# Kernel optimization log

Hardware: AMD Instinct MI355X
Metric: run time of the kernel (lower is better)

## Reference

```python
"""Hybrid decoder trunk with parallel head groups (Hymba-style integration).

Each layer: RMSNorm -> ONE combined input projection whose columns are split
between two head groups that read the same normalised input:
  group A (512 ch, 8 channel blocks): width-4 causal depthwise conv -> RG-LRU
    (Griffin) with block-diagonal recurrence / input gates, times SiLU gate path;
  group B (512 ch, 4 heads x 128): HGRN2 gated linear recurrence with state
    expansion (per-head 128x128 state, layer lower-bounded forget gate), chunkwise
    form, RMSNorm over head dim times SiLU output gate.
Group outputs are concatenated -> ONE output projection -> residual add.
Then a Gemma-3n style per-layer input embedding p[l] is projected to D_MODEL,
scaled by a sigmoid gate from the (normalised) residual stream and added.
Final RMSNorm.

Inputs:  x (BATCH, SEQ, D_MODEL) f32, p (DEPTH, BATCH, SEQ, 256) f32, weights.
Output:  (BATCH, SEQ, D_MODEL).
"""
import jax, jax.numpy as jnp
from jax import lax

D_MODEL = 1024
BATCH = 8
SEQ = 4096
DEPTH = 1

PLE_DIM = 256
D_RG = D_MODEL // 2
RG_BLOCKS = 8
RG_BLOCK = D_RG // RG_BLOCKS
CONV_WIDTH = 4
RG_C = 8.0
D_HG = D_MODEL // 2
HG_HEAD_DIM = 128
HG_HEADS = D_HG // HG_HEAD_DIM
HG_CHUNK = 64
D_MIX = D_RG + D_HG
D_IN = 2 * D_RG + 4 * D_HG
EPS = 1e-6


def rms_norm(x, w):
    xf = x.astype(jnp.float32)
    y = xf * lax.rsqrt(jnp.mean(xf * xf, axis=-1, keepdims=True) + EPS)
    return (y * w.astype(jnp.float32)).astype(x.dtype)


def causal_depthwise_conv(x, w, b):
    T = x.shape[1]
    xp = jnp.pad(x, ((0, 0), (CONV_WIDTH - 1, 0), (0, 0)))
    y = b
    for j in range(CONV_WIDTH):
        y = y + xp[:, j:j + T] * w[j]
    return y


def rg_lru(x, wa, ba, wx, bx, lam):
    B, T, _ = x.shape
    xf = x.astype(jnp.float32)
    xb = xf.reshape(B, T, RG_BLOCKS, RG_BLOCK)
    r = jax.nn.sigmoid(jnp.einsum('btgi,gij->btgj', xb, wa.astype(jnp.float32)).reshape(B, T, D_RG) + ba)
    i = jax.nn.sigmoid(jnp.einsum('btgi,gij->btgj', xb, wx.astype(jnp.float32)).reshape(B, T, D_RG) + bx)
    log_a = -RG_C * r * jax.nn.softplus(-lam.astype(jnp.float32))
    a = jnp.exp(log_a)
    mult = jnp.sqrt(-jnp.expm1(2.0 * log_a))
    mult = jnp.where(jnp.arange(T)[None, :, None] == 0, 1.0, mult)
    u = mult * (i * xf)

    def combine(left, right):
        a_l, b_l = left
        a_r, b_r = right
        return a_l * a_r, a_r * b_l + b_r

    _, h = lax.associative_scan(combine, (a, u), axis=1)
    return h.astype(x.dtype)


def gla_chunked(q, k, logf, v):
    B, T, H, K = q.shape
    V = v.shape[-1]
    C = HG_CHUNK
    N = T // C

    def chunks(t):
        return t.reshape(B, N, C, H, t.shape[-1]).transpose(0, 3, 1, 2, 4)

    q, k, logf, v = chunks(q), chunks(k), chunks(logf), chunks(v)
    b = jnp.cumsum(logf, axis=3)
    b_last = b[:, :, :, -1:, :]
    qe = q * jnp.exp(b)
    ke = k * jnp.exp(-b)
    scores = jnp.einsum('bhnck,bhnsk->bhncs', qe, ke)
    causal = jnp.tril(jnp.ones((C, C), dtype=bool))
    scores = jnp.where(causal, scores, 0.0)
    o_intra = jnp.einsum('bhncs,bhnsv->bhncv', scores, v)

    kd = k * jnp.exp(b_last - b)
    dS = jnp.einsum('bhnsk,bhnsv->bhnkv', kd, v)
    decay = jnp.exp(b_last[:, :, :, 0, :])

    def step(S, inp):
        d, ds = inp
        return d[..., None] * S + ds, S

    S0 = jnp.zeros((B, H, K, V), jnp.float32)
    _, S_prev = lax.scan(step, S0, (jnp.moveaxis(decay, 2, 0), jnp.moveaxis(dS, 2, 0)))
    o_inter = jnp.einsum('bhnck,nbhkv->bhncv', qe, S_prev)
    o = o_intra + o_inter
    return o.transpose(0, 2, 3, 1, 4).reshape(B, T, H, V)


def hgrn2_branch(q, fz, iv, g, lb, norm_w):
    B, T, _ = q.shape
    qf, fzf, ivf, gf = (t.astype(jnp.float32) for t in (q, fz, iv, g))
    lb = lb.astype(jnp.float32)
    f = lb + (1.0 - lb) * jax.nn.sigmoid(fzf)
    logf = jnp.log(f)
    k = (1.0 - lb) * jax.nn.sigmoid(-fzf)
    qs = jax.nn.silu(qf) * (HG_HEAD_DIM ** -0.5)
    heads = lambda t: t.reshape(B, T, HG_HEADS, HG_HEAD_DIM)
    o = gla_chunked(heads(qs), heads(k), heads(logf), heads(ivf))
    o = o * lax.rsqrt(jnp.mean(o * o, axis=-1, keepdims=True) + EPS) * norm_w.astype(jnp.float32)
    o = o.reshape(B, T, D_HG) * jax.nn.silu(gf)
    return o.astype(q.dtype)


def setup_inputs(seed: int = 0) -> dict:
    key = jax.random.key(seed)
    ks = jax.random.split(key, 20)
    f32 = jnp.float32
    nrm = lambda k, shape, scale: scale * jax.random.normal(k, shape, f32)
    u = jax.random.uniform(ks[10], (DEPTH, D_RG), f32, minval=0.9, maxval=0.999)
    s = u ** (1.0 / RG_C)
    rg_lambda = jnp.log(s) - jnp.log1p(-s)
    return {
        "x": jax.random.normal(ks[0], (BATCH, SEQ, D_MODEL), f32),
        "p": jax.random.normal(ks[1], (DEPTH, BATCH, SEQ, PLE_DIM), f32),
        "norm_mix_w": 1.0 + nrm(ks[2], (DEPTH, D_MODEL), 0.1),
        "w_in": nrm(ks[3], (DEPTH, D_MODEL, D_IN), D_MODEL ** -0.5),
        "conv_w": nrm(ks[4], (DEPTH, CONV_WIDTH, D_RG), CONV_WIDTH ** -0.5),
        "conv_b": nrm(ks[5], (DEPTH, D_RG), 0.01),
        "rg_wa": nrm(ks[6], (DEPTH, RG_BLOCKS, RG_BLOCK, RG_BLOCK), RG_BLOCK ** -0.5),
        "rg_ba": nrm(ks[7], (DEPTH, D_RG), 0.1),
        "rg_wx": nrm(ks[8], (DEPTH, RG_BLOCKS, RG_BLOCK, RG_BLOCK), RG_BLOCK ** -0.5),
        "rg_bx": nrm(ks[9], (DEPTH, D_RG), 0.1),
        "rg_lambda": rg_lambda,
        "hg_lb": nrm(ks[11], (DEPTH + 1, D_HG), 0.1),
        "hg_norm_w": 1.0 + nrm(ks[12], (DEPTH, HG_HEAD_DIM), 0.1),
        "w_out": nrm(ks[13], (DEPTH, D_MIX, D_MODEL), D_MIX ** -0.5),
        "ple_norm_w": 1.0 + nrm(ks[14], (DEPTH, D_MODEL), 0.1),
        "w_ple_gate": nrm(ks[15], (DEPTH, D_MODEL, D_MODEL), D_MODEL ** -0.5),
        "b_ple_gate": nrm(ks[16], (DEPTH, D_MODEL), 0.1),
        "w_ple_proj": nrm(ks[17], (DEPTH, PLE_DIM, D_MODEL), PLE_DIM ** -0.5),
        "final_norm_w": 1.0 + nrm(ks[18], (D_MODEL,), 0.1),
    }


def reference(x, p, norm_mix_w, w_in, conv_w, conv_b, rg_wa, rg_ba, rg_wx, rg_bx,
              rg_lambda, hg_lb, hg_norm_w, w_out, ple_norm_w, w_ple_gate, b_ple_gate,
              w_ple_proj, final_norm_w):
    lb_all = jnp.cumsum(jax.nn.softmax(hg_lb.astype(jnp.float32), axis=0), axis=0)
    split_at = [D_RG, 2 * D_RG, 2 * D_RG + D_HG, 2 * D_RG + 2 * D_HG, 2 * D_RG + 3 * D_HG]
    h = x
    for l in range(DEPTH):
        u = rms_norm(h, norm_mix_w[l])
        proj = u @ w_in[l]
        xa, ga, qb, fb, ib, gb = jnp.split(proj, split_at, axis=-1)
        xa = causal_depthwise_conv(xa, conv_w[l], conv_b[l])
        ya = rg_lru(xa, rg_wa[l], rg_ba[l], rg_wx[l], rg_bx[l], rg_lambda[l]) * jax.nn.silu(ga)
        yb = hgrn2_branch(qb, fb, ib, gb, lb_all[l], hg_norm_w[l])
        h = h + jnp.concatenate([ya, yb], axis=-1) @ w_out[l]
        gate = jax.nn.sigmoid(rms_norm(h, ple_norm_w[l]) @ w_ple_gate[l] + b_ple_gate[l])
        h = h + gate * (p[l] @ w_ple_proj[l])
    return rms_norm(h, final_norm_w)
```

## Files before the change

### kernel.hip

```cpp
#include <hip/hip_runtime.h>
#include <hip/hip_cooperative_groups.h>
#include <cstdio>
namespace cg = cooperative_groups;

#ifndef N_LAUNCHES
#define N_LAUNCHES 1
#endif

#define REP_G1 1
#define REP_P0 1
#define REP_SYNC 0
#define REP_G2 1
#define REP_G3 1
#define REP_G4 1
#define REP_H 1
#define REP_R 1
#ifndef CONC_BF16
#define CONC_BF16 false
#endif
#ifndef CONC_H
#define CONC_H true
#endif
#ifndef CONC_GATE
#define CONC_GATE true
// ... 194 lines not shown
            const char* a1 = cA + (size_t)(t + 1) * kstep;
            const char* a2 = last ? nA : cA + (size_t)(t + 2) * kstep; const char* b2 = last ? nB : cB + (size_t)(t + 2) * kstep;
            const char* a3 = a2 + kstep; const char* b3 = b2 + kstep;
            PG8_LDB(B0, 0, 0); PG8_SCHED; PG8_LDA(At, 0, 0); PG8_STAGE(PG8_SA(1, 1), a1 + hstep, voffA);
            PG8_WAIT_L(8); PG8_BAR; PG8_WAIT_L(0); PG8_MMA(0, 0, At, B0); PG8_BAR; PG8_SCHED;
            PG8_LDB(B1, 0, 1); PG8_STAGE(PG8_SB(0, 0), b2, voffB);
            PG8_BAR; PG8_WAIT_L(0); PG8_MMA(0, 1, At, B1); PG8_BAR;
            PG8_LDA(At, 0, 1); PG8_STAGE(PG8_SA(0, 0), a2, voffA);
            PG8_BAR; PG8_WAIT_L(0); PG8_MMA(1, 0, At, B0); PG8_BAR; PG8_SCHED;
            PG8_STAGE(PG8_SB(0, 1), b2 + hstep, voffB);
            PG8_WAIT_V(6); PG8_BAR; PG8_MMA(1, 1, At, B1); PG8_BAR;
            PG8_LDB(B0, 1, 0); PG8_SCHED; PG8_LDA(At, 1, 0); PG8_STAGE(PG8_SA(0, 1), a2 + hstep, voffA);
            PG8_WAIT_L(8); PG8_BAR; PG8_WAIT_L(0); PG8_MMA(0, 0, At, B0); PG8_BAR; PG8_SCHED;
            PG8_LDB(B1, 1, 1); PG8_STAGE(PG8_SB(1, 0), b3, voffB);
            PG8_BAR; PG8_WAIT_L(0); PG8_MMA(0, 1, At, B1); PG8_BAR;
            PG8_LDA(At, 1, 1); PG8_STAGE(PG8_SA(1, 0), a3, voffA);
            PG8_BAR; PG8_WAIT_L(0); PG8_MMA(1, 0, At, B0); PG8_BAR; PG8_SCHED;
            PG8_STAGE(PG8_SB(1, 1), b3 + hstep, voffB);
            PG8_WAIT_V(6); PG8_BAR; PG8_MMA(1, 1, At, B1); PG8_BAR;
        }
        if (Epi::CONC && wr == 0) PG8_BAR;
        E(acc, cur, wr, wc, fr, fq);
        if (Epi::CONC && wr == 1) PG8_BAR;
        if (!has_next) break;
#pragma unroll
        for (int a = 0; a < 2; ++a)
#pragma unroll
            for (int b = 0; b < 2; ++b)
#pragma unroll
                for (int m = 0; m < 4; ++m)
#pragma unroll
                    for (int n = 0; n < 2; ++n) acc[a][b][m][n] = (f32x4){0.f, 0.f, 0.f, 0.f};
        cur = nxt; cA = nA; cB = nB; ++ui;
    }
    PG8_WAIT_V(0);
    if (wr == 0) PG8_BAR;
    PG8_BAR;
#undef PG8_SA
#undef PG8_SB
#undef PG8_STAGE
#undef PG8_LDA
#undef PG8_LDB
#undef PG8_MMA
#undef PG8_WAIT_V
#undef PG8_WAIT_L
#undef PG8_BAR
#undef PG8_SCHED
}
}

DI void p0_prologue(const Args& a, LAS unsigned char* lds) {
    const int tid = threadIdx.x, lane = tid & 63, wave = __builtin_amdgcn_readfirstlane(tid >> 6);
    const int gtid = blockIdx.x * 512 + tid, gsz = gridDim.x * 512;
    const int gw = blockIdx.x * 8 + wave, nw = gridDim.x * 8;
    float* rss = (float*)(a.ws + WS_RSS1);
    for (int i = gtid; i < 2 * M_; i += gsz) rss[i] = 0.f;
    {
        LAS float* tile = (LAS float*)(lds + wave * 16640);
        for (int tix = gw; tix < 1344; tix += nw) {
            const float* W; const float* sc; bf16_t* O; int K, N, kt, nt;
            if (tix < 768) { W = a.in[3]; sc = a.in[2]; O = (bf16_t*)(a.ws + WS_WIN); K = 1024; N = 3072; kt = tix / 48; nt = tix % 48; }
            else if (tix < 1024) { const int t = tix - 768; W = a.in[13]; sc = nullptr; O = (bf16_t*)(a.ws + WS_WOUT); K = 1024; N = 1024; kt = t / 16; nt = t % 16; }
            else if (tix < 1280) { const int t = tix - 1024; W = a.in[15]; sc = a.in[14]; O = (bf16_t*)(a.ws + WS_WG); K = 1024; N = 1024; kt = t / 16; nt = t % 16; }
            else { const int t = tix - 1280; W = a.in[17]; sc = nullptr; O = (bf16_t*)(a.ws + WS_WP); K = 256; N = 1024; kt = t / 16; nt = t % 16; }
            const int r = lane >> 4, c4 = lane & 15;
            f32x4 v[16];
#pragma unroll
            for (int i = 0; i < 16; ++i) v[i] = *(const f32x4*)(W + (size_t)(kt * 64 + 4 * i + r) * N + nt * 64 + 4 * c4);
#pragma unroll
            for (int i = 0; i < 16; ++i) { const int kl = 4 * i + r; const float sv = sc ? sc[kt * 64 + kl] : 1.0f;
#pragma unroll
                for (int j = 0; j < 4; ++j) tile[kl * 65 + 4 * c4 + j] = v[i][j] * sv; }
#pragma unroll
            for (int it = 0; it < 8; ++it) { const int n = 8 * it + (lane >> 3), kq = lane & 7; float t8[8];
#pragma unroll
                for (int i = 0; i < 8; ++i) t8[i] = tile[(8 * kq + i) * 65 + n];
                u32x4 o; o.x = pk_bf16(t8[0], t8[1]); o.y = pk_bf16(t8[2], t8[3]); o.z = pk_bf16(t8[4], t8[5]); o.w = pk_bf16(t8[6], t8[7]);
                *(u32x4*)(O + (size_t)(nt * 64 + n) * K + kt * 64 + 8 * kq) = o; }
        }
    }
    {
        bf16_t* wrg = (bf16_t*)(a.ws + WS_WRG);
        for (int i = gtid; i < 65536; i += gsz) { const int mat = i >> 15, g = (i >> 12) & 7, j = (i >> 6) & 63, ii = i & 63;
            const float* src = mat ? a.in[8] : a.in[6]; wrg[i] = f2bf(src[(g * 64 + ii) * 64 + j]); }
    }
    {
        for (int row = 2 * gw; row < M_; row += 2 * nw) {
            const f32x4* xr = (const f32x4*)(a.in[0] + (size_t)row * D_);
            f32x4 v[8]; float ss0 = 0.f, ss1 = 0.f;
#pragma unroll
            for (int i = 0; i < 8; ++i) v[i] = __builtin_nontemporal_load(xr + lane + 64 * i);
#pragma unroll
            for (int i = 0; i < 4; ++i) { ss0 += (v[i][0] * v[i][0] + v[i][1] * v[i][1]) + (v[i][2] * v[i][2] + v[i][3] * v[i][3]); ss1 += (v[4 + i][0] * v[4 + i][0] + v[4 + i][1] * v[4 + i][1]) + (v[4 + i][2] * v[4 + i][2] + v[4 + i][3] * v[4 + i][3]); }
#pragma unroll
            for (int o = 1; o < 64; o <<= 1) { ss0 += __shfl_xor(ss0, o); ss1 += __shfl_xor(ss1, o); }
            const float r0 = rsqrtf(ss0 * (1.0f / 1024.0f) + EPS_), r1 = rsqrtf(ss1 * (1.0f / 1024.0f) + EPS_);
            if (lane == 0) { float* rsx = (float*)(a.ws + WS_RSX); rsx[row] = sqrtf(ss0 * (1.0f / 1024.0f) + EPS_); rsx[row + 1] = sqrtf(ss1 * (1.0f / 1024.0f) + EPS_); }
            u32x2* ur = (u32x2*)(a.ws + WS_U + (size_t)row * 2048);
#pragma unroll
            for (int i = 0; i < 8; ++i) { const float rr = (i < 4) ? r0 : r1; u32x2 o; o.x = pk_bf16(v[i][0] * rr, v[i][1] * rr); o.y = pk_bf16(v[i][2] * rr, v[i][3] * rr); ur[lane + 64 * i] = o; }
        }
    }
}

constexpr int HG_QE = 0, HG_KE = 17408, HG_KDT = 34816, HG_VT = 53248, HG_SB = 71680, HG_P = 106496, HG_OB = 115712, HG_TOT = 133120, HG_DEC = 137216, HG_PART = 137728;
#define MFMA32(a, b, c) __builtin_amdgcn_mfma_f32_32x32x16_bf16((a), (b), (c), 0, 0, 0)
#define MFMA16(a, b, c) __builtin_amdgcn_mfma_f32_16x16x32_bf16((a), (b), (c), 0, 0, 0)

template <bool PASS2>
DI void hgrn_item(const Args& a, LAS unsigned char* lds, int b, int h, int seg, int fuse_sid = -1) {
    const int tid = threadIdx.x, lane = tid & 63, w = __builtin_amdgcn_readfirstlane(tid >> 6);
    const int l31 = lane & 31, hh = lane >> 5, l15 = lane & 15, q4 = lane >> 4;
    const bf16_t* proj = (const bf16_t*)(a.ws + WS_PROJ);
    const int item = (b * 4 + h) * NSEG + seg;
    const int k0 = 2 * lane;
    const float* hglb = a.in[11];
    const float lb0 = rcpf_(1.0f + __expf(hglb[512 + 128 * h + k0] - hglb[128 * h + k0]));
    const float lb1 = rcpf_(1.0f + __expf(hglb[512 + 128 * h + k0 + 1] - hglb[128 * h + k0 + 1]));
    const int kt = w >> 1;
    f32x16 S[2];
#pragma unroll
    for (int i = 0; i < 2; ++i)
#pragma unroll
        for (int r = 0; r < 16; ++r) S[i][r] = 0.f;
    float* sseg = (float*)(a.ws + WS_SSEG); float* dseg = (float*)(a.ws + WS_DSEG);
    if (PASS2) {
        float En[32]; f32x4 Dn[4];
#define HG_CARRY_LOAD(sp_) do { const int it2_ = item - seg + (sp_); const float* E_ = sseg + (size_t)it2_ * 16384 + (size_t)w * 2048 + lane; const float* Dp_ = dseg + it2_ * 128 + 32 * kt + 4 * hh; \
            _Pragma("unroll") for (int g_ = 0; g_ < 4; ++g_) Dn[g_] = *(const f32x4*)(Dp_ + 8 * g_); \
            _Pragma("unroll") for (int q_ = 0; q_ < 32; ++q_) En[q_] = E_[q_ * 64]; } while (0)
        if (seg > 0) HG_CARRY_LOAD(0);
        for (int sp = 0; sp < seg; ++sp) {
            float Ec[32]; f32x4 Dc[4];
#pragma unroll
            for (int q = 0; q < 32; ++q) Ec[q] = En[q];
#pragma unroll
            for (int g = 0; g < 4; ++g) Dc[g] = Dn[g];
            if (sp + 1 < seg) HG_CARRY_LOAD(sp + 1);
#pragma unroll
            for (int g = 0; g < 4; ++g)
#pragma unroll
                for (int i = 0; i < 2; ++i)
#pragma unroll
                    for (int j = 0; j < 4; ++j) S[i][4 * g + j] = S[i][4 * g + j] * Dc[g][j] + Ec[i * 16 + 4 * g + j];
        }
#undef HG_CARRY_LOAD
    }
    float segtot0 = 0.f, segtot1 = 0.f;
    const size_t row0 = (size_t)b * T_ + (size_t)seg * SEGLEN;
    const bool rgdo = PASS2 && fuse_sid >= 0 && (fuse_sid & 31) != 0;
    const int rg_g = (fuse_sid >> 5) & 7;
    const size_t rg_row0 = (size_t)(fuse_sid >> 8) * T_ + (size_t)(fuse_sid & 31) * RG_SEGLEN;
    if (rgdo) {
        const int rb_ = fuse_sid >> 8, sseg = fuse_sid & 31; const f32x2* rgagg = (const f32x2*)(a.ws + WS_RGAGG);
        float hc[4];
#pragma unroll
        for (int tj = 0; tj < 4; ++tj) hc[tj] = 0.f;
        for (int sp0 = 0; sp0 < sseg; sp0 += 8) {
            f32x2 ag[8][4];
#pragma unroll
            for (int k = 0; k < 8; ++k)
#pragma unroll
                for (int tj = 0; tj < 4; ++tj) { const int sp = (sp0 + k < sseg) ? sp0 + k : sseg - 1; ag[k][tj] = rgagg[(size_t)(rb_ * RG_NSEG + sp) * 512 + 64 * rg_g + 16 * tj + l15]; }
#pragma unroll
            for (int k = 0; k < 8; ++k) { if (sp0 + k < sseg) {
#pragma unroll
                    for (int tj = 0; tj < 4; ++tj) hc[tj] = ag[k][tj].x * hc[tj] + ag[k][tj].y; } }
        }
        LAS float* const Xc = (LAS float*)(lds + 139264 + w * 256);
        if (q4 == 0) {
#pragma unroll
            for (int tj = 0; tj < 4; ++tj) Xc[16 * tj + l15] = hc[tj]; }
    }
    f32x4 nwv[4];
#pragma unroll
    for (int j = 0; j < 4; ++j) nwv[j] = *(const f32x4*)(a.in[12] + 8 * (tid & 7) + 64 * (j >> 1) + 4 * (j & 1));
    unsigned fzn[8], vn[8], qn[8];
#pragma unroll
    for (int i = 0; i < 8; ++i) { const size_t rr = row0 + 8 * w + i;
        fzn[i] = *(const unsigned*)(proj + pidx(rr, COL_FB + 128 * h) + k0); vn[i] = *(const unsigned*)(proj + pidx(rr, COL_IB + 128 * h) + k0); if (PASS2) qn[i] = *(const unsigned*)(proj + pidx(rr, COL_QB + 128 * h) + k0); }
    for (int c = 0; c < 8; ++c) {
        const size_t rb = row0 + 64 * c;
        unsigned fzw[8], vw[8], qw[8];
#pragma unroll
        for (int i = 0; i < 8; ++i) { fzw[i] = fzn[i]; vw[i] = vn[i]; if (PASS2) qw[i] = qn[i]; }
        if (c < 7) {
#pragma unroll
            for (int i = 0; i < 8; ++i) { const size_t rr = rb + 64 + 8 * w + i;
                fzn[i] = *(const unsigned*)(proj + pidx(rr, COL_FB + 128 * h) + k0); vn[i] = *(const unsigned*)(proj + pidx(rr, COL_IB + 128 * h) + k0); if (PASS2) qn[i] = *(const unsigned*)(proj + pidx(rr, COL_QB + 128 * h) + k0); } }
        u32x4 gpa, gpb;
        if (PASS2) { const bf16_t* gp = proj + pidx(rb + (tid >> 3), COL_GB + 128 * h) + 8 * (tid & 7); gpa = *(const u32x4*)gp; gpb = *(const u32x4*)(gp + 64); }
        float bl0[8], bl1[8], kk0[8], kk1[8]; float c0 = 0.f, c1 = 0.f;
#pragma unroll
        for (int i = 0; i < 8; ++i) {
            const float z0 = bf_lo(fzw[i]), z1 = bf_hi(fzw[i]);
            const float e0 = __expf(-z0), e1 = __expf(-z1);
            const float s0 = rcpf_(1.0f + e0), s1 = rcpf_(1.0f + e1);
            const float f0 = lb0 + (1.0f - lb0) * s0, f1 = lb1 + (1.0f - lb1) * s1;
            c0 += __logf(f0); c1 += __logf(f1); bl0[i] = c0; bl1[i] = c1;
            kk0[i] = (1.0f - lb0) * e0 * s0; kk1[i] = (1.0f - lb1) * e1 * s1;
        }
        *(LAS f32x2*)(lds + HG_TOT + (w * 128 + k0) * 4) = (f32x2){c0, c1};
        if (PASS2) {
#pragma unroll
            for (int i = 0; i < 2; ++i) { const int v = 32 * ((w & 1) * 2 + i) + l31;
#pragma unroll
                for (int g = 0; g < 4; ++g) { u32x2 o; o.x = pk_bf16(S[i][4 * g], S[i][4 * g + 1]); o.y = pk_bf16(S[i][4 * g + 2], S[i][4 * g + 3]);
                    *(LAS u32x2*)(lds + HG_SB + v * 272 + (32 * kt + 8 * g + 4 * hh) * 2) = o; } }
        }
        __syncthreads();
        float pre0 = 0.f, pre1 = 0.f, tot0 = 0.f, tot1 = 0.f;
#pragma unroll
        for (int g = 0; g < 8; ++g) { const f32x2 t = *(const LAS f32x2*)(lds + HG_TOT + (g * 128 + k0) * 4); if (g < w) { pre0 += t.x; pre1 += t.y; } tot0 += t.x; tot1 += t.y; }
        segtot0 += tot0; segtot1 += tot1;
        {
            float kd0[8], kd1[8];
#pragma unroll
            for (int i = 0; i < 8; ++i) {
                const float bb0 = pre0 + bl0[i], bb1 = pre1 + bl1[i];
                kd0[i] = kk0[i] * __expf(tot0 - bb0); kd1[i] = kk1[i] * __expf(tot1 - bb1);
                if (PASS2) {
                    const float eb0 = __expf(bb0), eb1 = __expf(bb1);
                    const float q0 = bf_lo(qw[i]), q1 = bf_hi(qw[i]);
                    const float qs0 = q0 * sigmoidf_(q0) * 0.08838834764831845f, qs1 = q1 * sigmoidf_(q1) * 0.08838834764831845f;
                    const int t = 8 * w + i;
                    *(LAS unsigned*)(lds + HG_QE + t * 272 + k0 * 2) = pk_bf16(qs0 * eb0, qs1 * eb1);
                    *(LAS unsigned*)(lds + HG_KE + t * 272 + k0 * 2) = pk_bf16(kk0[i] * rcpf_(eb0), kk1[i] * rcpf_(eb1));
                }
            }
            u32x4 o0, o1, p0, p1;
            o0.x = pk_bf16(kd0[0], kd0[1]); o0.y = pk_bf16(kd0[2], kd0[3]); o0.z = pk_bf16(kd0[4], kd0[5]); o0.w = pk_bf16(kd0[6], kd0[7]);
            o1.x = pk_bf16(kd1[0], kd1[1]); o1.y = pk_bf16(kd1[2], kd1[3]); o1.z = pk_bf16(kd1[4], kd1[5]); o1.w = pk_bf16(kd1[6], kd1[7]);
            p0.x = (vw[0] & 0xffffu) | (vw[1] << 16); p0.y = (vw[2] & 0xffffu) | (vw[3] << 16); p0.z = (vw[4] & 0xffffu) | (vw[5] << 16); p0.w = (vw[6] & 0xffffu) | (vw[7] << 16);
            p1.x = (vw[0] >> 16) | (vw[1] & 0xffff0000u); p1.y = (vw[2] >> 16) | (vw[3] & 0xffff0000u); p1.z = (vw[4] >> 16) | (vw[5] & 0xffff0000u); p1.w = (vw[6] >> 16) | (vw[7] & 0xffff0000u);
            *(LAS u32x4*)(lds + HG_KDT + k0 * 144 + 16 * w) = o0; *(LAS u32x4*)(lds + HG_KDT + (k0 + 1) * 144 + 16 * w) = o1;
            *(LAS u32x4*)(lds + HG_VT + k0 * 144 + 16 * w) = p0; *(LAS u32x4*)(lds + HG_VT + (k0 + 1) * 144 + 16 * w) = p1;
            if (w == 0) *(LAS f32x2*)(lds + HG_DEC + k0 * 4) = (f32x2){__expf(tot0), __expf(tot1)};
        }
        __syncthreads();
        u32x4 rgy0, rgy1, rgp0, rgp1;
        if (rgdo) { const size_t r = rg_row0 + 16 * c + (lane >> 2); const int c0 = 8 * (lane & 3);
            const bf16_t* yp = (const bf16_t*)(a.ws + WS_Y) + r * D_ + 64 * rg_g + c0; const bf16_t* pq = (const bf16_t*)(a.ws + WS_PG) + r * 512 + 64 * rg_g + c0;
            rgy0 = *(const u32x4*)yp; rgy1 = *(const u32x4*)(yp + 32); rgp0 = __builtin_nontemporal_load((const u32x4*)pq); rgp1 = __builtin_nontemporal_load((const u32x4*)(pq + 32)); }
        f32x16 o;
        const int vt = w >> 1, tt = w & 1;
        if (PASS2) {
            { const int ti = w >> 1;
#pragma unroll
// ... 98 lines not shown
        float cum0 = 0.f, cum1 = 0.f;
#pragma unroll
        for (int j = 0; j < 4; ++j) {
            unsigned fzw[8], vw[8];
#pragma unroll
            for (int q = 0; q < 8; ++q) { const size_t rr = rb + 8 * j + q; fzw[q] = *(const unsigned*)(proj + pidx(rr, COL_FB + 128 * h) + k0); vw[q] = *(const unsigned*)(proj + pidx(rr, COL_IB + 128 * h) + k0); }
            float c0[8], c1[8];
#pragma unroll
            for (int q = 0; q < 8; ++q) {
                const float z0 = bf_lo(fzw[q]), z1 = bf_hi(fzw[q]);
                const float e0 = __expf(-z0), e1 = __expf(-z1);
                const float s0 = rcpf_(1.0f + e0), s1 = rcpf_(1.0f + e1);
                cum0 += __logf(lb0 + om0 * s0); cum1 += __logf(lb1 + om1 * s1);
                c0[q] = om0 * e0 * s0 * __expf(-cum0); c1[q] = om1 * e1 * s1 * __expf(-cum1); }
            u32x4 o0, o1, p0, p1;
#pragma unroll
            for (int q = 0; q < 4; ++q) { o0[q] = pk_bf16(c0[2 * q], c0[2 * q + 1]); o1[q] = pk_bf16(c1[2 * q], c1[2 * q + 1]);
                p0[q] = (vw[2 * q] & 0xffffu) | (vw[2 * q + 1] << 16); p1[q] = (vw[2 * q] >> 16) | (vw[2 * q + 1] & 0xffff0000u); }
            *(LAS u32x4*)(lds + H1_KDT + k0 * 528 + (32 * w + 8 * j) * 2) = o0; *(LAS u32x4*)(lds + H1_KDT + (k0 + 1) * 528 + (32 * w + 8 * j) * 2) = o1;
            *(LAS u32x4*)(lds + H1_VT + k0 * 528 + (32 * w + 8 * j) * 2) = p0; *(LAS u32x4*)(lds + H1_VT + (k0 + 1) * 528 + (32 * w + 8 * j) * 2) = p1;
        }
        *(LAS f32x2*)(lds + H1_TOT + (w * 128 + k0) * 4) = (f32x2){cum0, cum1};
        __syncthreads();
        {
            float suf0 = 0.f, suf1 = 0.f, tot0 = 0.f, tot1 = 0.f;
#pragma unroll
            for (int g = 0; g < 8; ++g) { const f32x2 t = *(const LAS f32x2*)(lds + H1_TOT + (g * 128 + k0) * 4); if (g >= w) { suf0 += t.x; suf1 += t.y; } tot0 += t.x; tot1 += t.y; }
            *(LAS f32x2*)(lds + H1_SC + (w * 128 + k0) * 4) = (f32x2){__expf(suf0), __expf(suf1)};
            segtot0 += tot0; segtot1 += tot1;
            if (w == 0) *(LAS f32x2*)(lds + H1_DEC + k0 * 4) = (f32x2){__expf(tot0), __expf(tot1)};
        }
        __syncthreads();
        if (half) {
#pragma unroll
            for (int q = 0; q < 4; ++q) { const f32x4 d = *(const LAS f32x4*)(lds + H1_DEC + (32 * kt + 8 * q + 4 * hh) * 4);
#pragma unroll
                for (int i = 0; i < 2; ++i)
#pragma unroll
                    for (int j = 0; j < 4; ++j) S[i][4 * q + j] *= d[j]; } }
#pragma unroll 2
        for (int g = 0; g < 8; ++g) {
            f32x16 part[2];
#pragma unroll
            for (int i = 0; i < 2; ++i)
#pragma unroll
                for (int r = 0; r < 16; ++r) part[i][r] = 0.f;
#pragma unroll
            for (int st = 0; st < 2; ++st) { const bf16x8 fa = *(const LAS bf16x8*)(lds + H1_KDT + (32 * kt + l31) * 528 + (32 * g + 16 * st + 8 * hh) * 2);
#pragma unroll
                for (int i = 0; i < 2; ++i) { const bf16x8 fb = *(const LAS bf16x8*)(lds + H1_VT + (32 * ((w & 1) * 2 + i) + l31) * 528 + (32 * g + 16 * st + 8 * hh) * 2); part[i] = MFMA32(fa, fb, part[i]); } }
#pragma unroll
            for (int q = 0; q < 4; ++q) { const f32x4 sv = *(const LAS f32x4*)(lds + H1_SC + (g * 128 + 32 * kt + 8 * q + 4 * hh) * 4);
#pragma unroll
                for (int i = 0; i < 2; ++i)
#pragma unroll
                    for (int j = 0; j < 4; ++j) S[i][4 * q + j] += sv[j] * part[i][4 * q + j]; }
        }
        __syncthreads();
    }
    float* E = (float*)(a.ws + WS_SSEG) + (size_t)item * 16384 + (size_t)w * 2048 + lane;
#pragma unroll
    for (int i = 0; i < 2; ++i)
#pragma unroll
        for (int r = 0; r < 16; ++r) E[(i * 16 + r) * 64] = S[i][r];
    if (w == 0) *(f32x2*)((float*)(a.ws + WS_DSEG) + item * 128 + k0) = (f32x2){__expf(segtot0), __expf(segtot1)};
}

constexpr int RG_WAVE_LDS = 4352;

DI void rg_pass1(const Args& a, LAS unsigned char* lds, int sid) {
    const int lane = threadIdx.x & 63, w = __builtin_amdgcn_readfirstlane((int)(threadIdx.x >> 6));
    const int l15 = lane & 15, q4 = lane >> 4;
    const int b = sid >> 8, g = (sid >> 5) & 7, sseg = sid & 31;
    LAS float* const X0 = (LAS float*)(lds + w * 4 * RG_WAVE_LDS);
    const bf16_t* proj = (const bf16_t*)(a.ws + WS_PROJ);
    const int chl = 64 * g + lane;
    const float cw0 = a.in[4][chl], cw1 = a.in[4][512 + chl], cw2 = a.in[4][1024 + chl], cw3 = a.in[4][1536 + chl], cb = a.in[5][chl];
    bf16x8 BwA[4][2], BwX[4][2]; float cba[4], cbx[4], ccr[4];
    const bf16_t* wrg = (const bf16_t*)(a.ws + WS_WRG);
#pragma unroll
    for (int tj = 0; tj < 4; ++tj) { const int j = 16 * tj + l15;
#pragma unroll
        for (int st = 0; st < 2; ++st) { BwA[tj][st] = *(const bf16x8*)(wrg + ((size_t)(0 * 8 + g) * 64 + j) * 64 + 32 * st + 8 * q4); BwX[tj][st] = *(const bf16x8*)(wrg + ((size_t)(1 * 8 + g) * 64 + j) * 64 + 32 * st + 8 * q4); }
        cba[tj] = a.in[7][64 * g + j]; cbx[tj] = a.in[9][64 * g + j];
        const float lam = a.in[10][64 * g + j];
        const float sp = (lam < -15.f) ? -lam : log1pf(__expf(-lam));
        ccr[tj] = -8.0f * sp; }
    f32x2* rgagg = (f32x2*)(a.ws + WS_RGAGG);
    float hc[4], prun[4];
#pragma unroll
    for (int tj = 0; tj < 4; ++tj) { hc[tj] = 0.f; prun[tj] = 1.f; }
    const size_t row0 = (size_t)b * T_ + (size_t)sseg * RG_SEGLEN;
    float h1 = 0.f, h2 = 0.f, h3 = 0.f;
    if (sseg > 0) { h3 = bf1(proj[pidx(row0 - 3, COL_XA + 64 * g) + lane]); h2 = bf1(proj[pidx(row0 - 2, COL_XA + 64 * g) + lane]); h1 = bf1(proj[pidx(row0 - 1, COL_XA + 64 * g) + lane]); }
    bf16_t xn[16];
#pragma unroll
    for (int i = 0; i < 16; ++i) xn[i] = proj[pidx(row0 + i, COL_XA + 64 * g) + lane];
#pragma unroll 2
    for (int tl = 0; tl < 8; ++tl) {
        const size_t rb = row0 + 16 * tl;
        LAS float* const X = X0 + (tl & 1) * (RG_WAVE_LDS / 4);
        LAS float* const XP = X0 + (2 + (tl & 1)) * (RG_WAVE_LDS / 4);
        float xa[16];
#pragma unroll
        for (int i = 0; i < 16; ++i) xa[i] = bf1(xn[i]);
        if (tl < 7) {
#pragma unroll
            for (int i = 0; i < 16; ++i) xn[i] = proj[pidx(rb + 16 + i, COL_XA + 64 * g) + lane]; }
        f32x4 pcv0, pcv1;
        { const f32x4* p4 = (const f32x4*)a.in[1] + (size_t)sid * 1024 + tl * 128 + lane; pcv0 = __builtin_nontemporal_load(p4); pcv1 = __builtin_nontemporal_load(p4 + 64); }
        u32x4 gw0, gw1;
        { const bf16_t* gp = proj + pidx(rb + (lane >> 2), COL_GA + 64 * g) + 8 * (lane & 3); gw0 = *(const u32x4*)gp; gw1 = *(const u32x4*)(gp + 32); }
#pragma unroll
        for (int i = 0; i < 16; ++i) { const float x3 = (i >= 3) ? xa[i - 3] : (i == 2 ? h1 : (i == 1 ? h2 : h3)), x2 = (i >= 2) ? xa[i - 2] : (i == 1 ? h1 : h2), x1 = (i >= 1) ? xa[i - 1] : h1;
            X[i * 68 + lane] = cb + (cw0 * x3 + cw1 * x2) + (cw2 * x1 + cw3 * xa[i]); }
        h3 = xa[13]; h2 = xa[14]; h1 = xa[15];
        bf16x8 fa[2];
#pragma unroll
        for (int st = 0; st < 2; ++st) { const f32x4 lo = *(const LAS f32x4*)(X + l15 * 68 + 32 * st + 8 * q4), hi = *(const LAS f32x4*)(X + l15 * 68 + 32 * st + 8 * q4 + 4);
            u32x4 p; p.x = pk_bf16(lo[0], lo[1]); p.y = pk_bf16(lo[2], lo[3]); p.z = pk_bf16(hi[0], hi[1]); p.w = pk_bf16(hi[2], hi[3]); fa[st] = __builtin_bit_cast(bf16x8, p); }
        float hl[4][4], pc[4][4], pinc[4], hinc[4];
#pragma unroll
        for (int tj = 0; tj < 4; ++tj) {
            f32x4 ar = (f32x4){0.f, 0.f, 0.f, 0.f}, ax = (f32x4){0.f, 0.f, 0.f, 0.f};
            ar = MFMA16(fa[0], BwA[tj][0], ar); ar = MFMA16(fa[1], BwA[tj][1], ar); ax = MFMA16(fa[0], BwX[tj][0], ax); ax = MFMA16(fa[1], BwX[tj][1], ax);
            float hh = 0.f, pp = 1.f;
#pragma unroll
            for (int r = 0; r < 4; ++r) { const int t = 4 * q4 + r;
                const float rr = sigmoidf_(ar[r] + cba[tj]), ii = sigmoidf_(ax[r] + cbx[tj]);
                const float la = ccr[tj] * rr; const float av = __expf(la);
                const float x2 = 2.0f * la;
                const float em = (x2 > -0.35f) ? x2 * (1.0f + x2 * 0.5f * (1.0f + x2 * (1.0f / 3.0f) * (1.0f + x2 * 0.25f * (1.0f + x2 * 0.2f * (1.0f + x2 * (1.0f / 6.0f)))))) : (__expf(x2) - 1.0f);
                float mult = __builtin_amdgcn_sqrtf(-em);
                if (sseg == 0 && tl == 0 && t == 0) mult = 1.0f;
                const float uv = mult * ii * X[t * 68 + 16 * tj + l15];
                hh = av * hh + uv; pp *= av; hl[tj][r] = hh; pc[tj][r] = pp; }
            float pu = __shfl_up(pp, 16), hu = __shfl_up(hh, 16);
            if (q4 >= 1) { hh = pp * hu + hh; pp = pp * pu; }
            pu = __shfl_up(pp, 32); hu = __shfl_up(hh, 32);
            if (q4 >= 2) { hh = pp * hu + hh; pp = pp * pu; }
            pinc[tj] = pp; hinc[tj] = hh;
        }
#pragma unroll
        for (int tj = 0; tj < 4; ++tj) { float pe = __shfl_up(pinc[tj], 16), he = __shfl_up(hinc[tj], 16); if (q4 == 0) { pe = 1.f; he = 0.f; }
            const float hin = pe * hc[tj] + he, pin = pe * prun[tj];
#pragma unroll
            for (int r = 0; r < 4; ++r) { X[(4 * q4 + r) * 68 + 16 * tj + l15] = hl[tj][r] + pc[tj][r] * hin; XP[(4 * q4 + r) * 68 + 16 * tj + l15] = pc[tj][r] * pin; } }
#pragma unroll
        for (int tj = 0; tj < 4; ++tj) { const float pt = __shfl(pinc[tj], 48 + l15), ht = __shfl(hinc[tj], 48 + l15); hc[tj] = pt * hc[tj] + ht; prun[tj] *= pt; }
        {
            const int t = lane >> 2, c0 = 8 * (lane & 3);
            f32x4 hv[4], pv[4];
#pragma unroll
            for (int k = 0; k < 4; ++k) { hv[k] = *(const LAS f32x4*)(X + t * 68 + c0 + 32 * (k >> 1) + 4 * (k & 1)); pv[k] = *(const LAS f32x4*)(XP + t * 68 + c0 + 32 * (k >> 1) + 4 * (k & 1)); }
            u32x4 y0, y1, p0, p1;
#pragma unroll
            for (int k = 0; k < 2; ++k) {
                float g0 = bf_lo(gw0[2 * k]), g1 = bf_hi(gw0[2 * k]), g2 = bf_lo(gw0[2 * k + 1]), g3 = bf_hi(gw0[2 * k + 1]);
                g0 *= sigmoidf_(g0); g1 *= sigmoidf_(g1); g2 *= sigmoidf_(g2); g3 *= sigmoidf_(g3);
                y0[2 * k] = pk_bf16(hv[k][0] * g0, hv[k][1] * g1); y0[2 * k + 1] = pk_bf16(hv[k][2] * g2, hv[k][3] * g3);
                p0[2 * k] = pk_bf16(pv[k][0] * g0, pv[k][1] * g1); p0[2 * k + 1] = pk_bf16(pv[k][2] * g2, pv[k][3] * g3);
                g0 = bf_lo(gw1[2 * k]); g1 = bf_hi(gw1[2 * k]); g2 = bf_lo(gw1[2 * k + 1]); g3 = bf_hi(gw1[2 * k + 1]);
                g0 *= sigmoidf_(g0); g1 *= sigmoidf_(g1); g2 *= sigmoidf_(g2); g3 *= sigmoidf_(g3);
                y1[2 * k] = pk_bf16(hv[2 + k][0] * g0, hv[2 + k][1] * g1); y1[2 * k + 1] = pk_bf16(hv[2 + k][2] * g2, hv[2 + k][3] * g3);
                p1[2 * k] = pk_bf16(pv[2 + k][0] * g0, pv[2 + k][1] * g1); p1[2 * k + 1] = pk_bf16(pv[2 + k][2] * g2, pv[2 + k][3] * g3); }
            bf16_t* yp = (bf16_t*)(a.ws + WS_Y) + (rb + t) * D_ + 64 * g + c0;
            *(u32x4*)yp = y0; *(u32x4*)(yp + 32) = y1;
            bf16_t* pq = (bf16_t*)(a.ws + WS_PG) + (rb + t) * 512 + 64 * g + c0;
            *(u32x4*)pq = p0; *(u32x4*)(pq + 32) = p1;
            { u32x2* pb = (u32x2*)(a.ws + WS_PB) + (size_t)sid * 1024 + tl * 128 + lane; u32x2 o; o.x = pk_bf16(pcv0[0], pcv0[1]); o.y = pk_bf16(pcv0[2], pcv0[3]); pb[0] = o; o.x = pk_bf16(pcv1[0], pcv1[1]); o.y = pk_bf16(pcv1[2], pcv1[3]); pb[64] = o; }
        }
    }
    if (q4 == 0) {
#pragma unroll
        for (int tj = 0; tj < 4; ++tj) rgagg[(size_t)(b * RG_NSEG + sseg) * 512 + 64 * g + 16 * tj + l15] = (f32x2){prun[tj], hc[tj]}; }
}

DI void rg_pass2(const Args& a, LAS unsigned char* lds, int sid) {
    const int lane = threadIdx.x & 63, w = __builtin_amdgcn_readfirstlane((int)(threadIdx.x >> 6));
    const int l15 = lane & 15, q4 = lane >> 4;
    const int b = sid >> 8, g = (sid >> 5) & 7, sseg = sid & 31;
    if (sseg == 0) return;
    LAS float* const X = (LAS float*)(lds + w * 4 * RG_WAVE_LDS);
    const f32x2* rgagg = (const f32x2*)(a.ws + WS_RGAGG);
    float hc[4];
#pragma unroll
    for (int tj = 0; tj < 4; ++tj) hc[tj] = 0.f;
    for (int sp0 = 0; sp0 < sseg; sp0 += 8) {
        f32x2 ag[8][4];
#pragma unroll
        for (int k = 0; k < 8; ++k)
#pragma unroll
            for (int tj = 0; tj < 4; ++tj) { const int sp = (sp0 + k < sseg) ? sp0 + k : sseg - 1; ag[k][tj] = rgagg[(size_t)(b * RG_NSEG + sp) * 512 + 64 * g + 16 * tj + l15]; }
#pragma unroll
        for (int k = 0; k < 8; ++k) { if (sp0 + k < sseg) {
#pragma unroll
                for (int tj = 0; tj < 4; ++tj) hc[tj] = ag[k][tj].x * hc[tj] + ag[k][tj].y; } }
    }
    if (q4 == 0) {
#pragma unroll
        for (int tj = 0; tj < 4; ++tj) X[16 * tj + l15] = hc[tj]; }
    const int t = lane >> 2, c0 = 8 * (lane & 3);
    f32x4 cv[4];
#pragma unroll
    for (int k = 0; k < 4; ++k) cv[k] = *(const LAS f32x4*)(X + c0 + 32 * (k >> 1) + 4 * (k & 1));
    const size_t row0 = (size_t)b * T_ + (size_t)sseg * RG_SEGLEN;
#pragma unroll 2
    for (int t4 = 0; t4 < 2; ++t4) {
        u32x4 yv[4][2], pv[4][2];
#pragma unroll
        for (int q = 0; q < 4; ++q) { const size_t r = row0 + 16 * (4 * t4 + q) + t;
            const bf16_t* yp = (const bf16_t*)(a.ws + WS_Y) + r * D_ + 64 * g + c0; const bf16_t* pq = (const bf16_t*)(a.ws + WS_PG) + r * 512 + 64 * g + c0;
            yv[q][0] = *(const u32x4*)yp; yv[q][1] = *(const u32x4*)(yp + 32); pv[q][0] = __builtin_nontemporal_load((const u32x4*)pq); pv[q][1] = __builtin_nontemporal_load((const u32x4*)(pq + 32)); }
#pragma unroll
        for (int q = 0; q < 4; ++q) { const size_t r = row0 + 16 * (4 * t4 + q) + t; bf16_t* yp = (bf16_t*)(a.ws + WS_Y) + r * D_ + 64 * g + c0;
// ... 173 lines not shown
```

Before: 637.0 us.

## Fold log2e into RG gate weights, reuse exp(a) for expm1, simplify carry loads

Pre-scales the RG-LRU gate weights and biases by -log2(e), so each sigmoid becomes one native exp2 plus a reciprocal instead of a full sigmoid call. The expm1 fallback now reuses av*av instead of a second exp, and an empty asm barrier keeps both branches computed without divergence. The HGRN2 pass-2 carry loop drops its software-prefetched double buffer for direct loads, and the RG aggregate prefetch batch shrinks from 8 to 4, trading memory-level parallelism for fewer registers.

```diff
diff --git a/kernel.hip b/kernel.hip
--- a/kernel.hip
+++ b/kernel.hip
@@ -300,7 +300,7 @@
     {
         bf16_t* wrg = (bf16_t*)(a.ws + WS_WRG);
         for (int i = gtid; i < 65536; i += gsz) { const int mat = i >> 15, g = (i >> 12) & 7, j = (i >> 6) & 63, ii = i & 63;
-            const float* src = mat ? a.in[8] : a.in[6]; wrg[i] = f2bf(src[(g * 64 + ii) * 64 + j]); }
+            const float* src = mat ? a.in[8] : a.in[6]; wrg[i] = f2bf(src[(g * 64 + ii) * 64 + j] * (-1.44269504f)); }
     }
     {
         for (int row = 2 * gw; row < M_; row += 2 * nw) {
@@ -343,26 +343,15 @@
         for (int r = 0; r < 16; ++r) S[i][r] = 0.f;
     float* sseg = (float*)(a.ws + WS_SSEG); float* dseg = (float*)(a.ws + WS_DSEG);
     if (PASS2) {
-        float En[32]; f32x4 Dn[4];
-#define HG_CARRY_LOAD(sp_) do { const int it2_ = item - seg + (sp_); const float* E_ = sseg + (size_t)it2_ * 16384 + (size_t)w * 2048 + lane; const float* Dp_ = dseg + it2_ * 128 + 32 * kt + 4 * hh; \
-            _Pragma("unroll") for (int g_ = 0; g_ < 4; ++g_) Dn[g_] = *(const f32x4*)(Dp_ + 8 * g_); \
-            _Pragma("unroll") for (int q_ = 0; q_ < 32; ++q_) En[q_] = E_[q_ * 64]; } while (0)
-        if (seg > 0) HG_CARRY_LOAD(0);
-        for (int sp = 0; sp < seg; ++sp) {
-            float Ec[32]; f32x4 Dc[4];
-#pragma unroll
-            for (int q = 0; q < 32; ++q) Ec[q] = En[q];
-#pragma unroll
-            for (int g = 0; g < 4; ++g) Dc[g] = Dn[g];
-            if (sp + 1 < seg) HG_CARRY_LOAD(sp + 1);
-#pragma unroll
-            for (int g = 0; g < 4; ++g)
+        for (int sp = 0; sp < seg; ++sp) { const int it2 = item - seg + sp;
+            const float* E = sseg + (size_t)it2 * 16384 + (size_t)w * 2048 + lane; const float* Dp = dseg + it2 * 128 + 32 * kt + 4 * hh;
+#pragma unroll
+            for (int g = 0; g < 4; ++g) { const f32x4 d = *(const f32x4*)(Dp + 8 * g);
 #pragma unroll
                 for (int i = 0; i < 2; ++i)
 #pragma unroll
-                    for (int j = 0; j < 4; ++j) S[i][4 * g + j] = S[i][4 * g + j] * Dc[g][j] + Ec[i * 16 + 4 * g + j];
-        }
-#undef HG_CARRY_LOAD
+                    for (int j = 0; j < 4; ++j) S[i][4 * g + j] = S[i][4 * g + j] * d[j] + E[(i * 16 + 4 * g + j) * 64]; }
+        }
     }
     float segtot0 = 0.f, segtot1 = 0.f;
     const size_t row0 = (size_t)b * T_ + (size_t)seg * SEGLEN;
@@ -374,14 +363,14 @@
         float hc[4];
 #pragma unroll
         for (int tj = 0; tj < 4; ++tj) hc[tj] = 0.f;
-        for (int sp0 = 0; sp0 < sseg; sp0 += 8) {
-            f32x2 ag[8][4];
-#pragma unroll
-            for (int k = 0; k < 8; ++k)
+        for (int sp0 = 0; sp0 < sseg; sp0 += 4) {
+            f32x2 ag[4][4];
+#pragma unroll
+            for (int k = 0; k < 4; ++k)
 #pragma unroll
                 for (int tj = 0; tj < 4; ++tj) { const int sp = (sp0 + k < sseg) ? sp0 + k : sseg - 1; ag[k][tj] = rgagg[(size_t)(rb_ * RG_NSEG + sp) * 512 + 64 * rg_g + 16 * tj + l15]; }
 #pragma unroll
-            for (int k = 0; k < 8; ++k) { if (sp0 + k < sseg) {
+            for (int k = 0; k < 4; ++k) { if (sp0 + k < sseg) {
 #pragma unroll
                     for (int tj = 0; tj < 4; ++tj) hc[tj] = ag[k][tj].x * hc[tj] + ag[k][tj].y; } }
         }
@@ -646,7 +635,7 @@
     for (int tj = 0; tj < 4; ++tj) { const int j = 16 * tj + l15;
 #pragma unroll
         for (int st = 0; st < 2; ++st) { BwA[tj][st] = *(const bf16x8*)(wrg + ((size_t)(0 * 8 + g) * 64 + j) * 64 + 32 * st + 8 * q4); BwX[tj][st] = *(const bf16x8*)(wrg + ((size_t)(1 * 8 + g) * 64 + j) * 64 + 32 * st + 8 * q4); }
-        cba[tj] = a.in[7][64 * g + j]; cbx[tj] = a.in[9][64 * g + j];
+        cba[tj] = a.in[7][64 * g + j] * (-1.44269504f); cbx[tj] = a.in[9][64 * g + j] * (-1.44269504f);
         const float lam = a.in[10][64 * g + j];
         const float sp = (lam < -15.f) ? -lam : log1pf(__expf(-lam));
         ccr[tj] = -8.0f * sp; }
@@ -691,10 +680,13 @@
             float hh = 0.f, pp = 1.f;
 #pragma unroll
             for (int r = 0; r < 4; ++r) { const int t = 4 * q4 + r;
-                const float rr = sigmoidf_(ar[r] + cba[tj]), ii = sigmoidf_(ax[r] + cbx[tj]);
+                const float rr = rcpf_(1.0f + __builtin_amdgcn_exp2f(ar[r] + cba[tj])), ii = rcpf_(1.0f + __builtin_amdgcn_exp2f(ax[r] + cbx[tj]));
                 const float la = ccr[tj] * rr; const float av = __expf(la);
                 const float x2 = 2.0f * la;
-                const float em = (x2 > -0.35f) ? x2 * (1.0f + x2 * 0.5f * (1.0f + x2 * (1.0f / 3.0f) * (1.0f + x2 * 0.25f * (1.0f + x2 * 0.2f * (1.0f + x2 * (1.0f / 6.0f)))))) : (__expf(x2) - 1.0f);
+                const float emp = x2 * (1.0f + x2 * 0.5f * (1.0f + x2 * (1.0f / 3.0f) * (1.0f + x2 * 0.25f * (1.0f + x2 * 0.2f * (1.0f + x2 * (1.0f / 6.0f))))));
+                float eme = av * av - 1.0f;
+                asm volatile("" : "+v"(eme));
+                const float em = (x2 > -0.35f) ? emp : eme;
                 float mult = __builtin_amdgcn_sqrtf(-em);
                 if (sseg == 0 && tl == 0 && t == 0) mult = 1.0f;
                 const float uv = mult * ii * X[t * 68 + 16 * tj + l15];
```

After: 637.4 us (median of 2 runs). No clear change (+0.1%).
